# Kernel optimization log

Hardware: AMD Instinct MI355X
Metric: run time of the kernel (lower is better)

The kernel has to match this reference:

```python
"""One inference step of a 1-layer hybrid streaming encoder (parallel head groups).

Each layer (post-norm, DeepNorm residual scaling):
  proj = x @ w_in + b_in, with the columns split into
    conformer-conv group : GLU value a, GLU gate b            (2 x CONV_WIDTH)
    HGRN2 group          : q, forget logits f, input i, gate g (4 x HG_WIDTH)
  conv branch : u = a*sigmoid(b) -> causal depthwise conv (width 31) -> LayerNorm(channels) -> swish
  HGRN2 branch: f = lb + (1-lb)*sigmoid(f_logits), k = 1-f, q = swish(q), v = i;
                S_t = diag(f_t) S_{t-1} + k_t v_t^T, o_t = S_t^T q_t  (per head, chunkwise form)
                o -> RMSNorm(head dim) * swish(g)
  h = LayerNorm(alpha*x + concat(conv, hgrn) @ w_out)
  y = LayerNorm(alpha*h + SwiGLU(h))

Inputs:
  x_prompt   (BATCH, SEQ, D_MODEL)          first SEQ frames of new streams (positions 0..SEQ-1)
  x_sample   (DEC_BATCH, DEC_SEQ, D_MODEL)  next frames of running streams (positions PAST_LEN..)
  cache_conv (DEPTH, DEC_BATCH, CONV_KERNEL-1, CONV_WIDTH)   last 30 GLU rows before the depthwise conv
  state_hgrn (DEPTH, DEC_BATCH, HG_HEADS, HG_HEAD_DIM, HG_HEAD_DIM)  HGRN2 matrix state
  weights stacked with a leading DEPTH axis (lower bounds: DEPTH+1 slots).
Returns the tuple
  (y_prompt        (BATCH, SEQ, D_MODEL),
   y_sample        (DEC_BATCH, DEC_SEQ, D_MODEL),
   new_conv_prompt (DEPTH, BATCH, CONV_KERNEL-1, CONV_WIDTH),
   new_hgrn_prompt (DEPTH, BATCH, HG_HEADS, HG_HEAD_DIM, HG_HEAD_DIM),
   new_conv_sample (DEPTH, DEC_BATCH, CONV_KERNEL-1, CONV_WIDTH),
   new_hgrn_sample (DEPTH, DEC_BATCH, HG_HEADS, HG_HEAD_DIM, HG_HEAD_DIM))
"""
import jax, jax.numpy as jnp
from jax import lax

D_MODEL = 2048
BATCH = 4
SEQ = 2048
DEPTH = 1
DEC_BATCH = 32
DEC_SEQ = 16

CHUNK = 64
MIX_WIDTH = D_MODEL
CONV_WIDTH = MIX_WIDTH // 2
CONV_KERNEL = 31
CONV_STATE = CONV_KERNEL - 1
HG_WIDTH = MIX_WIDTH - CONV_WIDTH
HG_HEAD_DIM = 128
HG_HEADS = HG_WIDTH // HG_HEAD_DIM
HG_BLOCK = CHUNK // 4
D_FF = ((8 * D_MODEL + 767) // 768) * 256
IN_COLS = 2 * CONV_WIDTH + 4 * HG_WIDTH
SPLITS = [CONV_WIDTH, 2 * CONV_WIDTH, 2 * CONV_WIDTH + HG_WIDTH,
          2 * CONV_WIDTH + 2 * HG_WIDTH, 2 * CONV_WIDTH + 3 * HG_WIDTH]
ALPHA = (2.0 * DEPTH) ** 0.25
BETA = (8.0 * DEPTH) ** -0.25
LN_EPS = 1e-5


def layer_norm(x, g, b):
    xf = x.astype(jnp.float32)
    mu = jnp.mean(xf, -1, keepdims=True)
    var = jnp.mean(jnp.square(xf - mu), -1, keepdims=True)
    return ((xf - mu) * lax.rsqrt(var + LN_EPS) * g.astype(jnp.float32)
            + b.astype(jnp.float32)).astype(x.dtype)


def rms_norm(x, g):
    xf = x.astype(jnp.float32)
    return xf * lax.rsqrt(jnp.mean(jnp.square(xf), -1, keepdims=True) + LN_EPS) * g.astype(jnp.float32)


def conv_mixer(a, gate, hist, w_dw, b_dw, n_g, n_b):
    u = a * jax.nn.sigmoid(gate)
    u_ext = jnp.concatenate([hist.astype(u.dtype), u], axis=1)
    h = lax.conv_general_dilated(
        u_ext, w_dw[:, None, :].astype(u.dtype), window_strides=(1,), padding='VALID',
        dimension_numbers=('NWC', 'WIO', 'NWC'), feature_group_count=u.shape[-1])
    h = h + b_dw
    h = jax.nn.silu(layer_norm(h, n_g, n_b))
    return h, u_ext[:, -CONV_STATE:]


def hgrn2_block(S0, q, k, v, logf):
    L = q.shape[2]
    lc = jnp.cumsum(logf, axis=2)
    causal = jnp.tril(jnp.ones((L, L), dtype=bool))
    diff = lc[:, :, :, None, :] - lc[:, :, None, :, :]
    decay = jnp.exp(jnp.where(causal[None, None, :, :, None], diff, -jnp.inf))
    scores = jnp.einsum('bhtk,bhsk,bhtsk->bhts', q, k, decay)
    o = (jnp.einsum('bhts,bhsv->bhtv', scores, v)
         + jnp.einsum('bhtk,bhkv->bhtv', q * jnp.exp(lc), S0))
    lc_last = lc[:, :, -1:, :]
    k_to_end = k * jnp.exp(lc_last - lc)
    S1 = jnp.exp(lc_last[:, :, 0, :])[..., None] * S0 + jnp.einsum('bhsk,bhsv->bhkv', k_to_end, v)
    return S1, o


def hgrn2_scan(S0, q, k, v, logf):
    B, H, T, _ = q.shape
    n = T // HG_BLOCK

    def to_blocks(z):
        return jnp.moveaxis(z.reshape(B, H, n, HG_BLOCK, z.shape[-1]), 2, 0)

    def step(S, blk):
        return hgrn2_block(S, blk[0], blk[1], blk[2], blk[3])

    S_fin, o = lax.scan(step, S0, (to_blocks(q), to_blocks(k), to_blocks(v), to_blocks(logf)))
    o = jnp.moveaxis(o, 0, 2).reshape(B, H, T, HG_HEAD_DIM)
    return S_fin, o


def hgrn2_mixer(q_raw, f_raw, i_raw, g_raw, S0, lb, norm_g, seq_fn):
    B, T, _ = q_raw.shape

    def heads(z):
        return z.astype(jnp.float32).reshape(B, T, HG_HEADS, HG_HEAD_DIM).transpose(0, 2, 1, 3)

    f = lb + (1.0 - lb) * jax.nn.sigmoid(f_raw.astype(jnp.float32))
    f = heads(f)
    q = jax.nn.silu(heads(q_raw))
    S1, o = seq_fn(S0.astype(jnp.float32), q, 1.0 - f, heads(i_raw), jnp.log(f))
    o = rms_norm(o, norm_g)
    o = o.transpose(0, 2, 1, 3).reshape(B, T, HG_WIDTH) * jax.nn.silu(g_raw.astype(jnp.float32))
    return o.astype(q_raw.dtype), S1


def encoder_layer(x, conv_hist, hg_state, seq_fn, w_in, b_in, w_dw, b_dw, cn_g, cn_b, lb,
                  hg_norm_g, w_out, ln1_g, ln1_b, w_gate, w_up, w_down, ln2_g, ln2_b):
    proj = x @ w_in + b_in
    a, gate, q_raw, f_raw, i_raw, g_raw = jnp.split(proj, SPLITS, axis=-1)
    conv_out, conv_new = conv_mixer(a, gate, conv_hist, w_dw, b_dw, cn_g, cn_b)
    hg_out, hg_new = hgrn2_mixer(q_raw, f_raw, i_raw, g_raw, hg_state, lb, hg_norm_g, seq_fn)
    mixed = jnp.concatenate([conv_out, hg_out], axis=-1) @ w_out
    h = layer_norm(ALPHA * x + mixed, ln1_g, ln1_b)
    ffn = (jax.nn.silu(h @ w_gate) * (h @ w_up)) @ w_down
    y = layer_norm(ALPHA * h + ffn, ln2_g, ln2_b)
    return y, conv_new, hg_new


def setup_inputs(seed: int = 0) -> dict:
    key = jax.random.key(seed)
    ks = jax.random.split(key, 24)
    nrm = lambda k, s, sc: jax.random.normal(k, s, jnp.float32) * sc
    return {
        "x_prompt": nrm(ks[0], (BATCH, SEQ, D_MODEL), 1.0),
        "x_sample": nrm(ks[1], (DEC_BATCH, DEC_SEQ, D_MODEL), 1.0),
        "cache_conv": nrm(ks[2], (DEPTH, DEC_BATCH, CONV_STATE, CONV_WIDTH), 0.5),
        "state_hgrn": nrm(ks[3], (DEPTH, DEC_BATCH, HG_HEADS, HG_HEAD_DIM, HG_HEAD_DIM), 0.5),
        "w_in": nrm(ks[4], (DEPTH, D_MODEL, IN_COLS), D_MODEL ** -0.5),
        "b_in": nrm(ks[5], (DEPTH, IN_COLS), 0.02),
        "w_dw": nrm(ks[6], (DEPTH, CONV_KERNEL, CONV_WIDTH), CONV_KERNEL ** -0.5),
        "b_dw": nrm(ks[7], (DEPTH, CONV_WIDTH), 0.02),
        "conv_norm_g": 1.0 + nrm(ks[8], (DEPTH, CONV_WIDTH), 0.02),
        "conv_norm_b": nrm(ks[9], (DEPTH, CONV_WIDTH), 0.02),
        "hg_lower_bounds": nrm(ks[10], (DEPTH + 1, HG_WIDTH), 0.5),
        "hg_norm_g": 1.0 + nrm(ks[11], (DEPTH, HG_HEAD_DIM), 0.02),
        "w_out": nrm(ks[12], (DEPTH, MIX_WIDTH, D_MODEL), BETA * MIX_WIDTH ** -0.5),
        "ln1_g": 1.0 + nrm(ks[13], (DEPTH, D_MODEL), 0.02),
        "ln1_b": nrm(ks[14], (DEPTH, D_MODEL), 0.02),
        "w_gate": nrm(ks[15], (DEPTH, D_MODEL, D_FF), D_MODEL ** -0.5),
        "w_up": nrm(ks[16], (DEPTH, D_MODEL, D_FF), D_MODEL ** -0.5),
        "w_down": nrm(ks[17], (DEPTH, D_FF, D_MODEL), BETA * D_FF ** -0.5),
        "ln2_g": 1.0 + nrm(ks[18], (DEPTH, D_MODEL), 0.02),
        "ln2_b": nrm(ks[19], (DEPTH, D_MODEL), 0.02),
    }


def reference(x_prompt, x_sample, cache_conv, state_hgrn, w_in, b_in, w_dw, b_dw, conv_norm_g,
              conv_norm_b, hg_lower_bounds, hg_norm_g, w_out, ln1_g, ln1_b, w_gate, w_up, w_down,
              ln2_g, ln2_b):
    lb_all = jnp.cumsum(jax.nn.softmax(hg_lower_bounds.astype(jnp.float32), axis=0), axis=0)
    yp, ys = x_prompt, x_sample
    conv_p, hg_p, conv_s, hg_s = [], [], [], []
    for l in range(DEPTH):
        params = (w_in[l], b_in[l], w_dw[l], b_dw[l], conv_norm_g[l], conv_norm_b[l], lb_all[l],
                  hg_norm_g[l], w_out[l], ln1_g[l], ln1_b[l], w_gate[l], w_up[l], w_down[l],
                  ln2_g[l], ln2_b[l])
        hist0 = jnp.zeros((yp.shape[0], CONV_STATE, CONV_WIDTH), yp.dtype)
        S0 = jnp.zeros((yp.shape[0], HG_HEADS, HG_HEAD_DIM, HG_HEAD_DIM), jnp.float32)
        yp, cp, sp = encoder_layer(yp, hist0, S0, hgrn2_scan, *params)
        ys, cs, ss = encoder_layer(ys, cache_conv[l], state_hgrn[l], hgrn2_block, *params)
        conv_p.append(cp)
        hg_p.append(sp.astype(x_prompt.dtype))
        conv_s.append(cs.astype(cache_conv.dtype))
        hg_s.append(ss.astype(state_hgrn.dtype))
    return (yp, ys, jnp.stack(conv_p), jnp.stack(hg_p), jnp.stack(conv_s), jnp.stack(hg_s))
```

## Files before the change

kernel.hip:

```cpp
#include <hip/hip_runtime.h>
#include <hip/hip_cooperative_groups.h>
#include <cstdio>
#include <cstdint>
namespace cg = cooperative_groups;

#ifndef MK_ONE_LAUNCH
#define MK_ONE_LAUNCH 1
#endif

namespace pg8 {
#define PG8_LAS __attribute__((address_space(3)))
typedef unsigned short bf16_t;
typedef short bf16x8 __attribute__((ext_vector_type(8)));
typedef float f32x4 __attribute__((ext_vector_type(4)));
typedef unsigned u32x4 __attribute__((ext_vector_type(4)));
typedef unsigned u32x2 __attribute__((ext_vector_type(2)));
constexpr int BM = 256, BK = 64, HALF = 128, HTB = HALF * BK * 2, STAGE_BYTES = 8 * HTB, NXCD = 8, WGM = 8;

__host__ __device__ __forceinline__ int lds_byte(int r, int c) { const int st = (r >> 4) * 2 + (c >> 5), rr = r & 15, cc = c & 31, ob = rr * 64 + cc * 2; return st * 1024 + (ob ^ (((ob >> 9) & 1) << 5)); }
__host__ __device__ __forceinline__ void stage_rc(int b, int& R, int& C) { const int st = b / 1024, sb = b % 1024, swz = sb ^ (((sb >> 9) & 1) << 5); R = (st >> 1) * 16 + swz / 64; C = (st & 1) * 32 + (swz % 64) / 2; }
__host__ __device__ __forceinline__ int perm32(int rho) { const int n = rho >> 4, i = rho & 15; return 8 * (i >> 2) + 4 * n + (i & 3); }

struct Unit { int pm, pn, kt0, nkt, ks; };
struct Gemm { const bf16_t* A; const bf16_t* Bt; int M, N, K; };
// ... 303 lines not shown
    return v;
}

__device__ __forceinline__ void transpose_item(const float* W, int K, int N, bf16* WT, int k0, int n0, int dst_row0, LAS float* scr, int lane) {
#pragma unroll 8
    for (int i = 0; i < 32; ++i) { const int kk = 2 * i + (lane >> 5); scr[kk * 33 + (lane & 31)] = W[(size_t)(k0 + kk) * N + n0 + (lane & 31)]; }
    LDS_WAIT(); asm volatile("" ::: "memory");
    const int c = lane & 7;
#pragma unroll
    for (int j = 0; j < 4; ++j) { const int n = (lane >> 3) + 8 * j; const LAS float* s = scr + (8 * c) * 33 + n;
        v4u o; o.x = pk2(s[0 * 33], s[1 * 33]); o.y = pk2(s[2 * 33], s[3 * 33]); o.z = pk2(s[4 * 33], s[5 * 33]); o.w = pk2(s[6 * 33], s[7 * 33]);
        *(v4u*)(WT + (size_t)(dst_row0 + n) * K + k0 + 8 * c) = o; }
    LDS_WAIT(); asm volatile("" ::: "memory");
}

__device__ __forceinline__ void ln_row(const float* src, const float* part, int npart, size_t pstride, float alpha, float* dstf, bf16* dstb, const float* g, const float* b, int lane) {
    const f32x4* xr = (const f32x4*)src + lane;
    f32x4 v[8]; float s = 0.f;
#pragma unroll
    for (int j = 0; j < 8; ++j) v[j] = xr[64 * j];
    if (npart > 0) {
#pragma unroll
        for (int j = 0; j < 8; ++j) v[j] = v[j] * alpha;
        for (int p = 0; p < npart; ++p) { const f32x4* pr = (const f32x4*)(part + (size_t)p * pstride) + lane;
#pragma unroll
            for (int j = 0; j < 8; ++j) v[j] += pr[64 * j]; }
    }
#pragma unroll
    for (int j = 0; j < 8; ++j) s += (v[j].x + v[j].y) + (v[j].z + v[j].w);
    const float mean = wave_sum(s) * (1.f / D); float s2 = 0.f;
#pragma unroll
    for (int j = 0; j < 8; ++j) { v[j] = v[j] - mean; s2 += (v[j].x * v[j].x + v[j].y * v[j].y) + (v[j].z * v[j].z + v[j].w * v[j].w); }
    const float rstd = 1.f / sqrtf(wave_sum(s2) * (1.f / D) + LN_EPS);
#pragma unroll
    for (int j = 0; j < 8; ++j) {
        const f32x4 gg = ((const f32x4*)g)[lane + 64 * j], bb = ((const f32x4*)b)[lane + 64 * j];
        const f32x4 o = v[j] * rstd * gg + bb;
        if (dstf) ((f32x4*)dstf)[lane + 64 * j] = o;
        if (dstb) { v2u w; w.x = pk2(o.x, o.y); w.y = pk2(o.z, o.w); ((v2u*)dstb)[lane + 64 * j] = w; }
    }
}

#define XB_TMO      128
#define XB_XCNT(j)  (256  + 64 * (j))
#define XB_XSUB(j)  (1280 + 64 * (j))
#define XB_XGEN(j)  (2304 + 64 * (j))
#define XB_TOP      3328
#define XB_TOPGEN   3392
#define XCD_BAR_WORDS 3456
#define XB_SPIN_CAP (1u << 18)
__device__ __forceinline__ unsigned xb_ld(unsigned* p)              { return __hip_atomic_load(p, __ATOMIC_RELAXED, __HIP_MEMORY_SCOPE_AGENT); }
__device__ __forceinline__ unsigned xb_add(unsigned* p, unsigned v) { return __hip_atomic_fetch_add(p, v, __ATOMIC_RELAXED, __HIP_MEMORY_SCOPE_AGENT); }
__device__ __forceinline__ unsigned xb_xcc_id() { return (unsigned)__builtin_amdgcn_s_getreg((3 << 11) | 20) & 0xFu; }
#define XB_SPIN(cond, bar) do { unsigned _sp = 0; while (cond) { __builtin_amdgcn_s_sleep(1); \
    if ((++_sp & 255u) == 0u) { if (xb_ld(&(bar)[XB_TMO])) break; if (_sp > XB_SPIN_CAP) { atomicAdd(&(bar)[XB_TMO], 1u); break; } } } } while (0)
struct XcdBarrier { unsigned* bar; unsigned x; volatile LAS unsigned* st; };
__device__ __forceinline__ XcdBarrier xcd_barrier_post(unsigned* bar, volatile LAS unsigned* st) {
    XcdBarrier b; b.bar = bar; b.x = xb_xcc_id(); b.st = st;
    if (threadIdx.x == 0) (void)xb_add(&bar[XB_XCNT(b.x)], 1u);
    return b;
}
__device__ __forceinline__ void xcd_barrier_complete(unsigned* bar, unsigned x, unsigned& nloc, unsigned& nx) {
    const unsigned G = gridDim.x * gridDim.y * gridDim.z;
    unsigned sum, cnt, mine, sp = 0u;
    for (;;) {
        sum = 0u; cnt = 0u; mine = 0u;
#pragma unroll
        for (unsigned j = 0; j < 16; ++j) { const unsigned c = xb_ld(&bar[XB_XCNT(j)]); sum += c; cnt += (c > 0u) ? 1u : 0u; mine = (j == x) ? c : mine; }
        if (sum == G) break;
        __builtin_amdgcn_s_sleep(1);
        if ((++sp & 255u) == 0u) { if (xb_ld(&bar[XB_TMO])) break; if (sp > XB_SPIN_CAP) { atomicAdd(&bar[XB_TMO], 1u); break; } }
    }
    nloc = mine > 0u ? mine : 1u; nx = cnt > 0u ? cnt : 1u;
}
__device__ __forceinline__ void xcd_barrier(const XcdBarrier& b) {
    asm volatile("s_waitcnt vmcnt(0)" ::: "memory");
    __syncthreads();
    if (threadIdx.x == 0) {
        unsigned* bar = b.bar;
        __builtin_amdgcn_s_waitcnt(0);
        unsigned nloc = b.st[0], nx = b.st[1];
        if (nloc == 0u) { xcd_barrier_complete(bar, b.x, nloc, nx); b.st[0] = nloc; b.st[1] = nx; }
        const unsigned old = xb_add(&bar[XB_XSUB(b.x)], 1u);
        const unsigned gen = old / nloc;
        if (old + 1u == (gen + 1u) * nloc) {
            __builtin_amdgcn_fence(__ATOMIC_RELEASE, "agent");
            asm volatile("s_waitcnt vmcnt(0)" ::: "memory");
            const unsigned og = xb_add(&bar[XB_TOP], 1u);
            const unsigned tg = og / nx;
            if (og + 1u == (tg + 1u) * nx) xb_add(&bar[XB_TOPGEN], 1u);
            else XB_SPIN(xb_ld(&bar[XB_TOPGEN]) == tg, bar);
            __builtin_amdgcn_fence(__ATOMIC_ACQUIRE, "agent");
            xb_add(&bar[XB_XGEN(b.x)], 1u);
            asm volatile("s_waitcnt vmcnt(0)" ::: "memory");
        } else {
            XB_SPIN(xb_ld(&bar[XB_XGEN(b.x)]) == gen, bar);
            __builtin_amdgcn_fence(__ATOMIC_ACQUIRE, "agent");
            asm volatile("s_waitcnt vmcnt(0)" ::: "memory");
        }
    }
    __syncthreads();
}

struct Args { const float* in[20]; float* out; unsigned char* ws; int ph_lo, ph_hi; };

__global__ void __launch_bounds__(NWAVES * 64, 2) fwd_kernel(Args args) {
    extern __shared__ __attribute__((aligned(16))) unsigned char lds_raw[];
    LAS unsigned char* lds = (LAS unsigned char*)lds_raw;
    const int tid = threadIdx.x, lane = tid & 63, wave = __builtin_amdgcn_readfirstlane(tid >> 6);
    const int G = gridDim.x, bx = blockIdx.x;
    const int gt = bx * 512 + tid, NT = G * 512;
    const int gw = bx * NWAVES + wave, NGW = G * NWAVES;

#define x_prompt (args.in[0])
#define x_sample (args.in[1])
#define cache_conv (args.in[2])
#define state_hgrn (args.in[3])
#define w_in (args.in[4])
#define b_in (args.in[5])
#define w_dw (args.in[6])
#define b_dw (args.in[7])
#define cn_g (args.in[8])
#define cn_b (args.in[9])
#define hlb (args.in[10])
#define hg_ng (args.in[11])
#define w_out (args.in[12])
#define ln1_g (args.in[13])
#define ln1_b (args.in[14])
#define w_gate (args.in[15])
#define w_up (args.in[16])
#define w_down (args.in[17])
#define ln2_g (args.in[18])
#define ln2_b (args.in[19])
#define out (args.out)
#define ws (args.ws)
#define LB ((float*)(ws + WS_LB))
#define BIASP ((float*)(ws + WS_BIASP))
#define WIN ((bf16*)(ws + WS_WIN))
#define WOUT ((bf16*)(ws + WS_WOUT))
#define WGU ((bf16*)(ws + WS_WGU))
#define WDN ((bf16*)(ws + WS_WDN))
#define XB ((bf16*)(ws + WS_XB))
#define MIX ((bf16*)(ws + WS_MIX))
#define U ((bf16*)(ws + WS_U))
#define Q ((bf16*)(ws + WS_Q))
#define F ((float*)(ws + WS_F))
#define I ((bf16*)(ws + WS_I))
#define Gt ((bf16*)(ws + WS_G))
#define ACT ((bf16*)(ws + WS_ACT))
#define ST (out + O_ST)
#define DC (out + O_DC)

    const int lo = args.ph_lo, hi = args.ph_hi;
    volatile LAS unsigned* MISC = (volatile LAS unsigned*)(lds + 131072);
    if (tid < 16) MISC[tid] = 0u;
    __syncthreads();
    XcdBarrier xbar = xcd_barrier_post((unsigned*)ws, MISC + 8);
#ifndef PH_MASK
#define PH_MASK 0x3ff
#endif
#define IN(k) (((PH_MASK >> (k)) & 1) && lo <= (k) && (k) < hi)
#ifndef REP_MASK
#define REP_MASK 0
#endif
#define NREP(k) (1 + ((REP_MASK >> (k)) & 1))
#define SEAM(k) do { if (IN(k) && IN((k) + 1)) { xcd_barrier(xbar); } } while (0)
    if (hi > 1000) cg::this_grid().sync();

    if (IN(0)) for (int rep_ = 0; rep_ < NREP(0); ++rep_) { if (rep_) xcd_barrier(xbar);
        LAS float* scr = (LAS float*)(lds + wave * 16384);
        constexpr int I_IN = 32 * 192, I_OUT = 32 * 64, I_G = 32 * 176, I_DN = 88 * 64;
        constexpr int NITEMS = I_IN + I_OUT + 2 * I_G + I_DN;
        for (int it = gw; it < NITEMS; it += NGW) {
            int r = it; const float* W; int K, N; bf16* WT; int kind;
            if (r < I_IN) { kind = 0; W = w_in; K = D; N = NIN; WT = WIN; }
            else if ((r -= I_IN) < I_OUT) { kind = 1; W = w_out; K = D; N = D; WT = WOUT; }
            else if ((r -= I_OUT) < I_G) { kind = 2; W = w_gate; K = D; N = FF; WT = WGU; }
            else if ((r -= I_G) < I_G) { kind = 3; W = w_up; K = D; N = FF; WT = WGU; }
            else { r -= I_G; kind = 4; W = w_down; K = FF; N = D; WT = WDN; }
            const int nblk = N / 32, kb = r / nblk, nb = r % nblk, k0 = 64 * kb, n0 = 32 * nb;
            int dst;
            if (kind == 0) dst = n0 < 2048 ? ((n0 & 1023) >> 7) * 256 + (n0 >> 10) * 128 + (n0 & 127) : n0;
            else if (kind == 2) dst = (n0 >> 7) * 256 + (n0 & 127);
            else if (kind == 3) dst = (n0 >> 7) * 256 + 128 + (n0 & 127);
            else dst = n0;
            transpose_item(W, K, N, WT, k0, n0, dst, scr, lane);
        }
        constexpr int NV = M * D / 8, NVP = MP * D / 8;
        for (int i = gt; i < NV; i += NT) {
            const float* src = i < NVP ? x_prompt + (size_t)i * 8 : x_sample + (size_t)(i - NVP) * 8;
            const f32x4 a = *(const f32x4*)src, b = *(const f32x4*)(src + 4);
            v4u o; o.x = pk2(a.x, a.y); o.y = pk2(a.z, a.w); o.z = pk2(b.x, b.y); o.w = pk2(b.z, b.w);
            *(v4u*)(XB + (size_t)i * 8) = o;
        }
        for (int i = gt; i < 1024; i += NT) LB[i] = sigm(hlb[i] - hlb[1024 + i]);
        for (int i = gt; i < NIN; i += NT) { const int orig = i < 2048 ? ((i & 255) >> 7) * 1024 + (i >> 8) * 128 + (i & 127) : i; BIASP[i] = b_in[orig]; }
    }
    SEAM(0);
#ifdef EXTRA_SYNCS
    for (int i_ = 0; i_ < EXTRA_SYNCS; ++i_) cg::this_grid().sync();
#endif

    if (IN(1)) for (int rep_ = 0; rep_ < NREP(1); ++rep_) { if (rep_) xcd_barrier(xbar);
        pg8::Gemm g{XB, WIN, M, NIN, D}; pg8::StaticOrder S; S.init(M, NIN, D, G, bx);
        pg8::EpiProj E{U, Q, F, BIASP, LB};
        pg8::gemm_phase<pg8::EpiProj, pg8::StaticOrder, true, true>(lds, g, S, E);
    }
    SEAM(1);

    if (IN(2)) for (int rep_ = 0; rep_ < NREP(2); ++rep_) { if (rep_) xcd_barrier(xbar);
        LAS float* fl = (LAS float*)lds; LAS float* vl = (LAS float*)(lds + 8192);
        LAS float* redc = (LAS float*)(lds + 60000 / 16 * 16); LAS float* tot = redc + 128;
        for (int it = bx; it < 1024 + 1088; it += G) {
            __syncthreads();
            if (it < 1024) {
                const int bh = it >> 5, c = it & 31, b = bh >> 3, h = bh & 7;
                const int row0 = b * 2048 + c * 64;
                f32x2 Sa[8], Sb[8];
#pragma unroll
                for (int i = 0; i < 8; ++i) { Sa[i] = (f32x2){0.f, 0.f}; Sb[i] = (f32x2){0.f, 0.f}; }
                float dprod = 1.f;
                for (int sb = 0; sb < 4; ++sb) {
                    __syncthreads();
#pragma unroll
                    for (int e4 = 0; e4 < 4; ++e4) { const int e = tid + e4 * 512, t = e >> 7, k = e & 127; const size_t gi = (size_t)(row0 + sb * 16 + t) * 1024 + h * 128 + k;
                        fl[e] = F[gi]; vl[e] = bf2f(I[gi]); }
                    __syncthreads();
                    const CAS float* fbase = (const CAS float*)(F + (size_t)(row0 + sb * 16) * 1024 + h * 128 + wave * 16);
#pragma unroll 2
                    for (int t = 0; t < 16; ++t) {
                        const f32x16 f = *(const CAS f32x16*)(fbase + t * 1024);
                        const float va = vl[t * 128 + lane], vb = vl[t * 128 + 64 + lane];
                        const f32x2 va2 = (f32x2){va, va}, vb2 = (f32x2){vb, vb};
#pragma unroll
                        for (int i = 0; i < 8; ++i) { const f32x2 f2 = (f32x2){f[2 * i], f[2 * i + 1]};
                            Sa[i] = f2 * (Sa[i] - va2) + va2; Sb[i] = f2 * (Sb[i] - vb2) + vb2; }
                    }
                    if (tid < 128) {
#pragma unroll
                        for (int t = 0; t < 16; ++t) dprod *= fl[t * 128 + tid];
                    }
                }
                float* sp = ST + (size_t)it * 16384 + (size_t)(wave * 16) * 128 + lane;
#pragma unroll
                for (int i = 0; i < 8; ++i) { sp[(2 * i) * 128] = Sa[i].x; sp[(2 * i + 1) * 128] = Sa[i].y; sp[(2 * i) * 128 + 64] = Sb[i].x; sp[(2 * i + 1) * 128 + 64] = Sb[i].y; }
                if (tid < 128) DC[it * 128 + tid] = dprod;
            } else {
                const int m0 = (it - 1024) * 8;
                const bool samp = m0 >= MP;
                int t0, seq0; const float* hist = cache_conv;
                if (!samp) { t0 = m0 & 2047; seq0 = m0 - t0; }
                else { const int sbi = (m0 - MP) >> 4; t0 = (m0 - MP) & 15; seq0 = MP + sbi * 16; hist = cache_conv + (size_t)sbi * 30 * 1024; }
                LAS float* hbuf = (LAS float*)(lds + 16384);
                float s1[8], s2[8];
#pragma unroll
                for (int t = 0; t < 8; ++t) { s1[t] = 0.f; s2[t] = 0.f; }
#pragma unroll 1
                for (int p = 0; p < 2; ++p) {
                    const int c = tid + p * 512;
                    const unsigned cb2 = (unsigned)c * 2u, cb4 = (unsigned)c * 4u;
                    float w0[38];
#pragma unroll
                    for (int jj = 0; jj < 38; ++jj) {
                        const int tr = t0 - 30 + jj;
                        float a = 0.f;
                        if (tr >= 0) a = bf2f(*(const bf16*)((const char*)(U + (size_t)(seq0 + tr) * 1024) + cb2));
                        else if (samp) a = *(const float*)((const char*)(hist + (30 + tr) * 1024) + cb4);
                        w0[jj] = a;
                    }
                    float a0[8];
                    { const float bb = *(const float*)((const char*)b_dw + cb4);
#pragma unroll
                      for (int t = 0; t < 8; ++t) a0[t] = bb; }
#pragma unroll
                    for (int j = 0; j < 31; ++j) { const float wv = *(const float*)((const char*)(w_dw + j * 1024) + cb4);
#pragma unroll
                        for (int t = 0; t < 8; ++t) a0[t] += wv * w0[t + j]; }
#pragma unroll
                    for (int t = 0; t < 8; ++t) { hbuf[t * 1024 + c] = a0[t]; s1[t] += a0[t]; s2[t] += a0[t] * a0[t]; }
                }
                float st[16];
#pragma unroll
                for (int t = 0; t < 8; ++t) { st[t] = wave_sum(s1[t]); st[8 + t] = wave_sum(s2[t]); }
                if (lane == 0) {
#pragma unroll
                    for (int i = 0; i < 16; ++i) redc[wave * 16 + i] = st[i];
                }
                __syncthreads();
                if (tid < 16) { float s = 0.f;
#pragma unroll
                    for (int w = 0; w < 8; ++w) s += redc[w * 16 + tid];
                    tot[tid] = s; }
                __syncthreads();
                const int c = 2 * tid;
                const f32x2 gg = *(const f32x2*)(cn_g + c), bb2 = *(const f32x2*)(cn_b + c);
#pragma unroll
                for (int t = 0; t < 8; ++t) {
                    const float mu = tot[t] * (1.f / 1024.f); float var = tot[8 + t] * (1.f / 1024.f) - mu * mu; var = var > 0.f ? var : 0.f;
                    const float rstd = 1.f / sqrtf(var + LN_EPS);
                    const f32x2 hv = *(const LAS f32x2*)(hbuf + t * 1024 + c);
                    float y0 = (hv.x - mu) * rstd * gg.x + bb2.x, y1 = (hv.y - mu) * rstd * gg.y + bb2.y;
                    y0 = y0 * sigm(y0); y1 = y1 * sigm(y1);
                    *(unsigned*)(MIX + (size_t)(m0 + t) * 2048 + c) = pk2(y0, y1);
                }
            }
        }
        for (int i = gt; i < 4 * 30 * 1024; i += NT) { const int b = i / 30720, j = (i >> 10) % 30, c = i & 1023;
            out[O_NCP + i] = bf2f(U[(size_t)(b * 2048 + 2018 + j) * 1024 + c]); }
        for (int i = gt; i < 32 * 30 * 1024; i += NT) { const int sb = i / 30720, j = (i >> 10) % 30, c = i & 1023;
            out[O_NCS + i] = j < 14 ? cache_conv[(size_t)sb * 30720 + (16 + j) * 1024 + c] : bf2f(U[(size_t)(MP + sb * 16 + j - 14) * 1024 + c]); }
    }
    SEAM(2);

    if (IN(3)) {
        for (int e = gt; e < 32 * 4096; e += NT) {
            const int bh = e >> 12, r = e & 4095, k = r >> 5, v4 = r & 31;
            f32x4 S = (f32x4){0.f, 0.f, 0.f, 0.f};
#pragma unroll 8
            for (int c = 0; c < 32; ++c) {
                f32x4* p = (f32x4*)(ST + ((size_t)(bh * 32 + c) * 128 + k) * 128 + v4 * 4);
                const f32x4 A = *p; const float d = DC[(bh * 32 + c) * 128 + k];
                *p = S; S = S * d + A;
            }
            *(f32x4*)(out + O_NHP + ((size_t)bh * 128 + k) * 128 + v4 * 4) = S;
        }
    }
    SEAM(3);

    if (IN(4)) for (int rep_ = 0; rep_ < NREP(4); ++rep_) { if (rep_) xcd_barrier(xbar);
        LAS float* vl = (LAS float*)lds; LAS float* red = (LAS float*)(lds + 8192);
        for (int it = bx; it < 1024 + 256; it += G) {
            int row0, h, nsb; const float* sinit; float* sfin = nullptr;
            if (it < 1024) { const int bh = it >> 5, c = it & 31; h = bh & 7; row0 = (bh >> 3) * 2048 + c * 64; nsb = 4; sinit = ST + (size_t)it * 16384; }
            else { const int j = it - 1024; h = j & 7; row0 = MP + (j >> 3) * 16; nsb = 1; sinit = state_hgrn + (size_t)j * 16384; sfin = out + O_NHS + (size_t)j * 16384; }
            f32x2 Sa[8], Sb[8];
            { const float* sp = sinit + (size_t)(wave * 16) * 128 + lane;
#pragma unroll
              for (int i = 0; i < 8; ++i) { Sa[i] = (f32x2){sp[(2 * i) * 128], sp[(2 * i + 1) * 128]}; Sb[i] = (f32x2){sp[(2 * i) * 128 + 64], sp[(2 * i + 1) * 128 + 64]}; } }
            for (int sb = 0; sb < nsb; ++sb) {
                __syncthreads();
#pragma unroll
                for (int e4 = 0; e4 < 4; ++e4) { const int e = tid + e4 * 512, t = e >> 7, k = e & 127; const size_t gi = (size_t)(row0 + sb * 16 + t) * 1024 + h * 128 + k;
                    vl[e] = bf2f(I[gi]); }
                __syncthreads();
                const CAS float* fbase = (const CAS float*)(F + (size_t)(row0 + sb * 16) * 1024 + h * 128 + wave * 16);
                const CAS unsigned* qbase = (const CAS unsigned*)(Q + (size_t)(row0 + sb * 16) * 1024 + h * 128 + wave * 16);
#pragma unroll 2
                for (int t = 0; t < 16; ++t) {
                    const f32x16 f = *(const CAS f32x16*)(fbase + t * 1024);
                    const u32x8 qp = *(const CAS u32x8*)(qbase + t * 512);
                    const float va = vl[t * 128 + lane], vb = vl[t * 128 + 64 + lane];
                    const f32x2 va2 = (f32x2){va, va}, vb2 = (f32x2){vb, vb};
                    f32x2 oa = (f32x2){0.f, 0.f}, ob = (f32x2){0.f, 0.f};
#pragma unroll
                    for (int i = 0; i < 8; ++i) { const f32x2 f2 = (f32x2){f[2 * i], f[2 * i + 1]};
                        const f32x2 q2 = (f32x2){__uint_as_float(qp[i] << 16), __uint_as_float(qp[i] & 0xffff0000u)};
                        Sa[i] = f2 * (Sa[i] - va2) + va2; Sb[i] = f2 * (Sb[i] - vb2) + vb2;
                        oa += q2 * Sa[i]; ob += q2 * Sb[i]; }
                    red[(wave * 16 + t) * 128 + lane] = oa.x + oa.y; red[(wave * 16 + t) * 128 + 64 + lane] = ob.x + ob.y;
                }
                __syncthreads();
#pragma unroll
                for (int tt = 0; tt < 2; ++tt) {
                    const int t = wave * 2 + tt;
                    float o0 = 0.f, o1 = 0.f;
#pragma unroll
                    for (int q8 = 0; q8 < 8; ++q8) { o0 += red[(q8 * 16 + t) * 128 + lane]; o1 += red[(q8 * 16 + t) * 128 + 64 + lane]; }
                    const float ss = wave_sum(o0 * o0 + o1 * o1);
                    const float r = 1.f / sqrtf(ss * (1.f / 128.f) + LN_EPS);
                    const size_t m = (size_t)(row0 + sb * 16 + t);
                    const float g0 = bf2f(Gt[m * 1024 + h * 128 + lane]), g1 = bf2f(Gt[m * 1024 + h * 128 + 64 + lane]);
                    MIX[m * 2048 + 1024 + h * 128 + lane] = (bf16)f2bf(o0 * r * hg_ng[lane] * g0);
                    MIX[m * 2048 + 1024 + h * 128 + 64 + lane] = (bf16)f2bf(o1 * r * hg_ng[64 + lane] * g1);
                }
            }
            if (sfin) { float* sp = sfin + (size_t)(wave * 16) * 128 + lane;
#pragma unroll
                for (int i = 0; i < 8; ++i) { sp[(2 * i) * 128] = Sa[i].x; sp[(2 * i + 1) * 128] = Sa[i].y; sp[(2 * i) * 128 + 64] = Sb[i].x; sp[(2 * i + 1) * 128 + 64] = Sb[i].y; } }
        }
        __syncthreads();
    }
    SEAM(4);

    if (IN(5)) for (int rep_ = 0; rep_ < NREP(5); ++rep_) { if (rep_) xcd_barrier(xbar);
        pg8::Gemm g{MIX, WOUT, M, D, D}; pg8::StaticOrder S; S.init(M, D, D, G, bx, MP, SPLIT5);
        pg8::EpiRes E{x_prompt, x_sample, out, MP, ALPHA, (float*)(ws + WS_PB5)};
        pg8::gemm_phase<pg8::EpiRes, pg8::StaticOrder, true, true>(lds, g, S, E);
    }
    SEAM(5);

    if (IN(6)) {
        for (int m = gw; m < M; m += NGW) {
            if (m < MP) ln_row(out + (size_t)m * D, nullptr, 0, 0, 1.f, out + (size_t)m * D, XB + (size_t)m * D, ln1_g, ln1_b, lane);
            else ln_row(x_sample + (size_t)(m - MP) * D, (const float*)(ws + WS_PB5) + (size_t)(m - MP) * D, SPLIT5, (size_t)MS * D, ALPHA, out + (size_t)m * D, XB + (size_t)m * D, ln1_g, ln1_b, lane);
        }
    }
    SEAM(6);

    if (IN(7)) for (int rep_ = 0; rep_ < NREP(7); ++rep_) { if (rep_) xcd_barrier(xbar);
        pg8::Gemm g{XB, WGU, M, 2 * FF, D}; pg8::StaticOrder S; S.init(M, 2 * FF, D, G, bx);
        pg8::EpiGateUp E{ACT, FF};
        pg8::gemm_phase<pg8::EpiGateUp, pg8::StaticOrder, true, true>(lds, g, S, E);
    }
    SEAM(7);

    if (IN(8)) {
        pg8::Gemm g{ACT, WDN, M, D, FF}; pg8::StaticOrder S; S.init(M, D, FF, G, bx, MP, SPLIT8);
        pg8::EpiRes E{out, out + (size_t)MP * D, out, MP, ALPHA, (float*)(ws + WS_PB8)};
        pg8::gemm_phase<pg8::EpiRes, pg8::StaticOrder, true, true>(lds, g, S, E);
    }
    SEAM(8);

    if (IN(9)) {
        for (int m = gw; m < M; m += NGW) {
            if (m < MP) ln_row(out + (size_t)m * D, nullptr, 0, 0, 1.f, out + (size_t)m * D, nullptr, ln2_g, ln2_b, lane);
            else ln_row(out + (size_t)m * D, (const float*)(ws + WS_PB8) + (size_t)(m - MP) * D, SPLIT8, (size_t)MS * D, ALPHA, out + (size_t)m * D, nullptr, ln2_g, ln2_b, lane);
        }
    }
#undef IN
#undef SEAM
}

#undef x_prompt
#undef x_sample
#undef cache_conv
#undef state_hgrn
#undef w_in
#undef b_in
#undef w_dw
#undef b_dw
#undef cn_g
#undef cn_b
#undef hlb
#undef hg_ng
#undef w_out
#undef ln1_g
#undef ln1_b
#undef w_gate
#undef w_up
#undef w_down
#undef ln2_g
#undef ln2_b
#undef out
#undef ws
#undef LB
#undef BIASP
#undef WIN
#undef WOUT
#undef WGU
#undef WDN
#undef XB
#undef MIX
#undef U
#undef Q
#undef F
#undef I
#undef Gt
#undef ACT
#undef ST
#undef DC

extern "C" void kernel_launch(void* const* d_in, const int* in_sizes, int n_in, void* d_out, int out_size, void* d_ws, size_t ws_size, hipStream_t stream) {
    static int grid = 0;
    if (grid == 0) {
        int dev = 0, cus = 0, per_cu = 0;
        if (n_in != 20 || ws_size < WS_END) { fprintf(stderr, "kernel_launch: unexpected n_in %d / ws_size %zu\n", n_in, ws_size); grid = -1; return; }
        if (hipGetDevice(&dev) != hipSuccess || hipDeviceGetAttribute(&cus, hipDeviceAttributeMultiprocessorCount, dev) != hipSuccess) { grid = -1; return; }
        if (hipFuncSetAttribute((const void*)fwd_kernel, hipFuncAttributeMaxDynamicSharedMemorySize, LDS_BYTES) != hipSuccess) { fprintf(stderr, "kernel_launch: hipFuncSetAttribute failed\n"); grid = -1; return; }
        if (hipOccupancyMaxActiveBlocksPerMultiprocessor(&per_cu, (const void*)fwd_kernel, NWAVES * 64, LDS_BYTES) != hipSuccess || per_cu < 1) { fprintf(stderr, "kernel_launch: occupancy query says %d\n", per_cu); }
        (void)hipGetLastError();
        grid = cus;
    }
    if (grid < 0) return;
    if (hipMemsetAsync(d_ws, 0, 16384, stream) != hipSuccess) { fprintf(stderr, "kernel_launch: memset failed\n"); return; }
    Args a{};
    for (int i = 0; i < 20; ++i) a.in[i] = (const float*)d_in[i];
    a.out = (float*)d_out; a.ws = (unsigned char*)d_ws;
#if MK_ONE_LAUNCH
    a.ph_lo = 0; a.ph_hi = N_PHASES;
    void* kargs[] = {&a};
    hipError_t e = hipLaunchCooperativeKernel((const void*)fwd_kernel, dim3(grid), dim3(NWAVES * 64), kargs, LDS_BYTES, stream);
    if (e != hipSuccess) fprintf(stderr, "cooperative launch failed: %s (grid %d)\n", hipGetErrorString(e), grid);
#else
    for (int p = 0; p < N_PHASES; ++p) {
        a.ph_lo = p; a.ph_hi = p + 1;
        hipLaunchKernelGGL(fwd_kernel, dim3(grid), dim3(NWAVES * 64), LDS_BYTES, stream, a);
    }
#endif
}
```

Baseline: 1.389 ms.

## Rewrite HGRN2 prompt chunk state and output phases as MFMA chunkwise matmuls

Replaces the per-timestep sequential recurrence in the prompt chunk-state phase and the prompt output phase with the chunkwise formulation. Decay cumulative sums are computed in log2 space, and the decayed keys, queries and values are staged in LDS as bf16. The intra-chunk state, the masked intra-chunk attention and the inter-chunk contribution are then computed with 16x16x32 bf16 MFMA instructions. The cross-chunk prefix phase switches to a transposed state layout with vectorised decay loads. This moves the recurrence from serial VALU work onto the matrix cores, at the cost of bf16 rounding of the decay-scaled operands and possible overflow or underflow from the exp2(-prefix) factors.

```diff
diff --git a/kernel.hip b/kernel.hip
--- a/kernel.hip
+++ b/kernel.hip
@@ -479,7 +479,7 @@
 #define DC (out + O_DC)
 
     const int lo = args.ph_lo, hi = args.ph_hi;
-    volatile LAS unsigned* MISC = (volatile LAS unsigned*)(lds + 131072);
+    volatile LAS unsigned* MISC = (volatile LAS unsigned*)(lds + LDS_BYTES - 64);
     if (tid < 16) MISC[tid] = 0u;
     __syncthreads();
     XcdBarrier xbar = xcd_barrier_post((unsigned*)ws, MISC + 8);
@@ -536,42 +536,52 @@
     SEAM(1);
 
     if (IN(2)) for (int rep_ = 0; rep_ < NREP(2); ++rep_) { if (rep_) xcd_barrier(xbar);
-        LAS float* fl = (LAS float*)lds; LAS float* vl = (LAS float*)(lds + 8192);
         LAS float* redc = (LAS float*)(lds + 60000 / 16 * 16); LAS float* tot = redc + 128;
         for (int it = bx; it < 1024 + 1088; it += G) {
             __syncthreads();
             if (it < 1024) {
                 const int bh = it >> 5, c = it & 31, b = bh >> 3, h = bh & 7;
                 const int row0 = b * 2048 + c * 64;
-                f32x2 Sa[8], Sb[8];
-#pragma unroll
-                for (int i = 0; i < 8; ++i) { Sa[i] = (f32x2){0.f, 0.f}; Sb[i] = (f32x2){0.f, 0.f}; }
-                float dprod = 1.f;
-                for (int sb = 0; sb < 4; ++sb) {
-                    __syncthreads();
-#pragma unroll
-                    for (int e4 = 0; e4 < 4; ++e4) { const int e = tid + e4 * 512, t = e >> 7, k = e & 127; const size_t gi = (size_t)(row0 + sb * 16 + t) * 1024 + h * 128 + k;
-                        fl[e] = F[gi]; vl[e] = bf2f(I[gi]); }
-                    __syncthreads();
-                    const CAS float* fbase = (const CAS float*)(F + (size_t)(row0 + sb * 16) * 1024 + h * 128 + wave * 16);
-#pragma unroll 2
-                    for (int t = 0; t < 16; ++t) {
-                        const f32x16 f = *(const CAS f32x16*)(fbase + t * 1024);
-                        const float va = vl[t * 128 + lane], vb = vl[t * 128 + 64 + lane];
-                        const f32x2 va2 = (f32x2){va, va}, vb2 = (f32x2){vb, vb};
-#pragma unroll
-                        for (int i = 0; i < 8; ++i) { const f32x2 f2 = (f32x2){f[2 * i], f[2 * i + 1]};
-                            Sa[i] = f2 * (Sa[i] - va2) + va2; Sb[i] = f2 * (Sb[i] - vb2) + vb2; }
-                    }
-                    if (tid < 128) {
-#pragma unroll
-                        for (int t = 0; t < 16; ++t) dprod *= fl[t * 128 + tid];
-                    }
-                }
-                float* sp = ST + (size_t)it * 16384 + (size_t)(wave * 16) * 128 + lane;
-#pragma unroll
-                for (int i = 0; i < 8; ++i) { sp[(2 * i) * 128] = Sa[i].x; sp[(2 * i + 1) * 128] = Sa[i].y; sp[(2 * i) * 128 + 64] = Sb[i].x; sp[(2 * i + 1) * 128 + 64] = Sb[i].y; }
-                if (tid < 128) DC[it * 128 + tid] = dprod;
+                LAS bf16* KEt = (LAS bf16*)lds;
+                LAS bf16* Vt = (LAS bf16*)(lds + 18432);
+                LAS float* Tq = (LAS float*)(lds + 36864);
+                const int k = tid & 127, qtr = __builtin_amdgcn_readfirstlane(tid >> 7);
+                float lf[16], kk[16]; unsigned short iv[16];
+#pragma unroll
+                for (int s_ = 0; s_ < 16; ++s_) { const size_t gi = (size_t)(row0 + qtr * 16 + s_) * 1024 + h * 128 + k; const float f = F[gi]; lf[s_] = __log2f(f); kk[s_] = 1.0f - f; iv[s_] = I[gi]; }
+                float run = 0.f; float suf[16];
+#pragma unroll
+                for (int s_ = 15; s_ >= 0; --s_) { suf[s_] = run; run += lf[s_]; }
+                Tq[qtr * 128 + k] = run;
+                { v4u w0, w1;
+                  w0.x = iv[0] | ((unsigned)iv[1] << 16); w0.y = iv[2] | ((unsigned)iv[3] << 16); w0.z = iv[4] | ((unsigned)iv[5] << 16); w0.w = iv[6] | ((unsigned)iv[7] << 16);
+                  w1.x = iv[8] | ((unsigned)iv[9] << 16); w1.y = iv[10] | ((unsigned)iv[11] << 16); w1.z = iv[12] | ((unsigned)iv[13] << 16); w1.w = iv[14] | ((unsigned)iv[15] << 16);
+                  *(LAS v4u*)(Vt + k * 72 + qtr * 16) = w0; *(LAS v4u*)(Vt + k * 72 + qtr * 16 + 8) = w1; }
+                __syncthreads();
+                float later = 0.f, total = 0.f;
+#pragma unroll
+                for (int q2 = 0; q2 < 4; ++q2) { const float tq = Tq[q2 * 128 + k]; total += tq; later += q2 > qtr ? tq : 0.f; }
+                { float ke[16];
+#pragma unroll
+                  for (int s_ = 0; s_ < 16; ++s_) ke[s_] = kk[s_] * exp2f(suf[s_] + later);
+                  v4u w0, w1;
+                  w0.x = pk2(ke[0], ke[1]); w0.y = pk2(ke[2], ke[3]); w0.z = pk2(ke[4], ke[5]); w0.w = pk2(ke[6], ke[7]);
+                  w1.x = pk2(ke[8], ke[9]); w1.y = pk2(ke[10], ke[11]); w1.z = pk2(ke[12], ke[13]); w1.w = pk2(ke[14], ke[15]);
+                  *(LAS v4u*)(KEt + k * 72 + qtr * 16) = w0; *(LAS v4u*)(KEt + k * 72 + qtr * 16 + 8) = w1; }
+                if (qtr == 0) DC[it * 128 + k] = exp2f(total);
+                __syncthreads();
+                { const int r = lane & 15, q = lane >> 4;
+                  const pg8::bf16x8 a0 = *(const LAS pg8::bf16x8*)(Vt + (16 * wave + r) * 72 + 8 * q), a1 = *(const LAS pg8::bf16x8*)(Vt + (16 * wave + r) * 72 + 8 * q + 32);
+                  float* sp = ST + (size_t)it * 16384 + (size_t)(16 * wave + 4 * q) * 128 + r;
+#pragma unroll
+                  for (int kt = 0; kt < 8; ++kt) {
+                      const pg8::bf16x8 b0 = *(const LAS pg8::bf16x8*)(KEt + (16 * kt + r) * 72 + 8 * q), b1 = *(const LAS pg8::bf16x8*)(KEt + (16 * kt + r) * 72 + 8 * q + 32);
+                      f32x4 acc = (f32x4){0.f, 0.f, 0.f, 0.f};
+                      acc = __builtin_amdgcn_mfma_f32_16x16x32_bf16(a0, b0, acc, 0, 0, 0);
+                      acc = __builtin_amdgcn_mfma_f32_16x16x32_bf16(a1, b1, acc, 0, 0, 0);
+#pragma unroll
+                      for (int j = 0; j < 4; ++j) sp[j * 128 + 16 * kt] = acc[j];
+                  } }
             } else {
                 const int m0 = (it - 1024) * 8;
                 const bool samp = m0 >= MP;
@@ -641,15 +651,16 @@
 
     if (IN(3)) {
         for (int e = gt; e < 32 * 4096; e += NT) {
-            const int bh = e >> 12, r = e & 4095, k = r >> 5, v4 = r & 31;
+            const int bh = e >> 12, r = e & 4095, v = r >> 5, k4 = r & 31;
             f32x4 S = (f32x4){0.f, 0.f, 0.f, 0.f};
 #pragma unroll 8
             for (int c = 0; c < 32; ++c) {
-                f32x4* p = (f32x4*)(ST + ((size_t)(bh * 32 + c) * 128 + k) * 128 + v4 * 4);
-                const f32x4 A = *p; const float d = DC[(bh * 32 + c) * 128 + k];
+                f32x4* p = (f32x4*)(ST + ((size_t)(bh * 32 + c) * 128 + v) * 128 + k4 * 4);
+                const f32x4 A = *p; const f32x4 d = *(const f32x4*)(DC + (bh * 32 + c) * 128 + k4 * 4);
                 *p = S; S = S * d + A;
             }
-            *(f32x4*)(out + O_NHP + ((size_t)bh * 128 + k) * 128 + v4 * 4) = S;
+            float* o = out + O_NHP + (size_t)bh * 16384 + (size_t)(k4 * 4) * 128 + v;
+            o[0] = S.x; o[128] = S.y; o[256] = S.z; o[384] = S.w;
         }
     }
     SEAM(3);
@@ -657,6 +668,100 @@
     if (IN(4)) for (int rep_ = 0; rep_ < NREP(4); ++rep_) { if (rep_) xcd_barrier(xbar);
         LAS float* vl = (LAS float*)lds; LAS float* red = (LAS float*)(lds + 8192);
         for (int it = bx; it < 1024 + 256; it += G) {
+          if (it < 1024) {
+            const int bh = it >> 5, c = it & 31, h = bh & 7, row0 = (bh >> 3) * 2048 + c * 64;
+            LAS bf16* St = (LAS bf16*)lds;
+            LAS bf16* QD = (LAS bf16*)(lds + 34816);
+            LAS bf16* Vt = (LAS bf16*)(lds + 52224);
+            LAS bf16* Pm = (LAS bf16*)(lds + 70656);
+            LAS bf16* QDI = (LAS bf16*)(lds + 79872);
+            LAS bf16* KD = (LAS bf16*)(lds + 97280);
+            LAS float* Tq = (LAS float*)(lds + 140800);
+            LAS float* Ob = (LAS float*)(lds + 79872);
+            __syncthreads();
+            const int k = tid & 127, qtr = __builtin_amdgcn_readfirstlane(tid >> 7);
+            float pre[16], kk[16], qq[16]; unsigned short iv[16];
+#pragma unroll
+            for (int s_ = 0; s_ < 16; ++s_) { const size_t gi = (size_t)(row0 + qtr * 16 + s_) * 1024 + h * 128 + k; const float f = F[gi]; pre[s_] = __log2f(f); kk[s_] = 1.0f - f; qq[s_] = bf2f(Q[gi]); iv[s_] = I[gi]; }
+            { const float* sp = ST + (size_t)it * 16384;
+#pragma unroll
+              for (int j = 0; j < 8; ++j) { const int e = tid + 512 * j, v = e >> 5, k4 = e & 31; const f32x4 x = *(const f32x4*)(sp + (size_t)e * 4);
+                  v2u w; w.x = pk2(x.x, x.y); w.y = pk2(x.z, x.w); *(LAS v2u*)(St + v * 136 + k4 * 4) = w; } }
+#pragma unroll
+            for (int s_ = 1; s_ < 16; ++s_) pre[s_] += pre[s_ - 1];
+            const float tot = pre[15];
+            Tq[qtr * 128 + k] = tot;
+            { v4u w0, w1;
+              w0.x = iv[0] | ((unsigned)iv[1] << 16); w0.y = iv[2] | ((unsigned)iv[3] << 16); w0.z = iv[4] | ((unsigned)iv[5] << 16); w0.w = iv[6] | ((unsigned)iv[7] << 16);
+              w1.x = iv[8] | ((unsigned)iv[9] << 16); w1.y = iv[10] | ((unsigned)iv[11] << 16); w1.z = iv[12] | ((unsigned)iv[13] << 16); w1.w = iv[14] | ((unsigned)iv[15] << 16);
+              *(LAS v4u*)(Vt + k * 72 + qtr * 16) = w0; *(LAS v4u*)(Vt + k * 72 + qtr * 16 + 8) = w1; }
+            const int kdoff = qtr == 0 ? 0 : (qtr == 1 ? 16 : (qtr == 2 ? 48 : 96));
+#pragma unroll
+            for (int s_ = 0; s_ < 16; ++s_) {
+                QDI[(16 * qtr + s_) * 136 + k] = (bf16)f2bf(qq[s_] * exp2f(pre[s_]));
+                KD[(kdoff + 16 * qtr + s_) * 136 + k] = (bf16)f2bf(kk[s_] * exp2f(-pre[s_]));
+            }
+            __syncthreads();
+            { float lb_ = 0.f;
+#pragma unroll
+              for (int q2 = 0; q2 < 4; ++q2) lb_ += q2 < qtr ? Tq[q2 * 128 + k] : 0.f;
+#pragma unroll
+              for (int s_ = 0; s_ < 16; ++s_) QD[(16 * qtr + s_) * 136 + k] = (bf16)f2bf(qq[s_] * exp2f(pre[s_] + lb_));
+              float gap = 0.f;
+              for (int i = qtr + 1; i < 4; ++i) {
+                  const int off = i == 1 ? 16 : (i == 2 ? 48 : 96);
+#pragma unroll
+                  for (int s_ = 0; s_ < 16; ++s_) KD[(off + 16 * qtr + s_) * 136 + k] = (bf16)f2bf(kk[s_] * exp2f((tot - pre[s_]) + gap));
+                  gap += Tq[i * 128 + k];
+              } }
+            __syncthreads();
+            const int r = lane & 15, q = lane >> 4;
+            for (int n = wave; n < 10; n += 8) {
+                const int i = n == 0 ? 0 : (n < 3 ? 1 : (n < 6 ? 2 : 3)), j = n - (i == 0 ? 0 : (i == 1 ? 1 : (i == 2 ? 3 : 6)));
+                const int off = i == 0 ? 0 : (i == 1 ? 16 : (i == 2 ? 48 : 96));
+                f32x4 acc = (f32x4){0.f, 0.f, 0.f, 0.f};
+#pragma unroll
+                for (int ks = 0; ks < 4; ++ks) {
+                    const pg8::bf16x8 a = *(const LAS pg8::bf16x8*)(QDI + (16 * i + r) * 136 + 8 * q + 32 * ks);
+                    const pg8::bf16x8 bq = *(const LAS pg8::bf16x8*)(KD + (off + 16 * j + r) * 136 + 8 * q + 32 * ks);
+                    acc = __builtin_amdgcn_mfma_f32_16x16x32_bf16(a, bq, acc, 0, 0, 0);
+                }
+#pragma unroll
+                for (int jj = 0; jj < 4; ++jj) { const float x = (i != j || r <= 4 * q + jj) ? acc[jj] : 0.f; Pm[(16 * i + 4 * q + jj) * 72 + 16 * j + r] = (bf16)f2bf(x); }
+            }
+            if (wave == 2 || wave == 3) { const int i = wave == 2 ? 0 : 2, j = i + 1;
+#pragma unroll
+                for (int jj = 0; jj < 4; ++jj) Pm[(16 * i + 4 * q + jj) * 72 + 16 * j + r] = (bf16)0; }
+            __syncthreads();
+            { const int i = wave >> 1, vt0 = 4 * (wave & 1);
+              pg8::bf16x8 pa[2], qa[4];
+#pragma unroll
+              for (int ks = 0; ks < 2; ++ks) pa[ks] = *(const LAS pg8::bf16x8*)(Pm + (16 * i + r) * 72 + 8 * q + 32 * ks);
+#pragma unroll
+              for (int ks = 0; ks < 4; ++ks) qa[ks] = *(const LAS pg8::bf16x8*)(QD + (16 * i + r) * 136 + 8 * q + 32 * ks);
+#pragma unroll
+              for (int vv = 0; vv < 4; ++vv) { const int vt = vt0 + vv;
+                  f32x4 acc = (f32x4){0.f, 0.f, 0.f, 0.f};
+                  acc = __builtin_amdgcn_mfma_f32_16x16x32_bf16(pa[0], *(const LAS pg8::bf16x8*)(Vt + (16 * vt + r) * 72 + 8 * q), acc, 0, 0, 0);
+                  if (i >= 2) acc = __builtin_amdgcn_mfma_f32_16x16x32_bf16(pa[1], *(const LAS pg8::bf16x8*)(Vt + (16 * vt + r) * 72 + 8 * q + 32), acc, 0, 0, 0);
+#pragma unroll
+                  for (int ks = 0; ks < 4; ++ks) acc = __builtin_amdgcn_mfma_f32_16x16x32_bf16(qa[ks], *(const LAS pg8::bf16x8*)(St + (16 * vt + r) * 136 + 8 * q + 32 * ks), acc, 0, 0, 0);
+#pragma unroll
+                  for (int jj = 0; jj < 4; ++jj) Ob[(16 * i + 4 * q + jj) * 132 + 16 * vt + r] = acc[jj];
+              } }
+            __syncthreads();
+#pragma unroll 2
+            for (int tt = 0; tt < 8; ++tt) {
+                const int t = wave * 8 + tt;
+                const float o0 = Ob[t * 132 + lane], o1 = Ob[t * 132 + 64 + lane];
+                const float ss = wave_sum(o0 * o0 + o1 * o1);
+                const float rr = 1.f / sqrtf(ss * (1.f / 128.f) + LN_EPS);
+                const size_t m = (size_t)(row0 + t);
+                const float g0 = bf2f(Gt[m * 1024 + h * 128 + lane]), g1 = bf2f(Gt[m * 1024 + h * 128 + 64 + lane]);
+                MIX[m * 2048 + 1024 + h * 128 + lane] = (bf16)f2bf(o0 * rr * hg_ng[lane] * g0);
+                MIX[m * 2048 + 1024 + h * 128 + 64 + lane] = (bf16)f2bf(o1 * rr * hg_ng[64 + lane] * g1);
+            }
+          } else {
             int row0, h, nsb; const float* sinit; float* sfin = nullptr;
             if (it < 1024) { const int bh = it >> 5, c = it & 31; h = bh & 7; row0 = (bh >> 3) * 2048 + c * 64; nsb = 4; sinit = ST + (size_t)it * 16384; }
             else { const int j = it - 1024; h = j & 7; row0 = MP + (j >> 3) * 16; nsb = 1; sinit = state_hgrn + (size_t)j * 16384; sfin = out + O_NHS + (size_t)j * 16384; }
@@ -704,6 +809,7 @@
             if (sfin) { float* sp = sfin + (size_t)(wave * 16) * 128 + lane;
 #pragma unroll
                 for (int i = 0; i < 8; ++i) { sp[(2 * i) * 128] = Sa[i].x; sp[(2 * i + 1) * 128] = Sa[i].y; sp[(2 * i) * 128 + 64] = Sb[i].x; sp[(2 * i + 1) * 128 + 64] = Sb[i].y; } }
+          }
         }
         __syncthreads();
     }
```

New measurement: 1.227 ms. -11.6%, faster.
